# Kernel optimization log

Hardware: AMD Instinct MI355X
Metric: run time of the kernel (lower is better)

The kernel has to match this reference:

```python
import jax
import jax.numpy as jnp
from jax import lax


D_MODEL = 2048
BATCH = 4
SEQ = 8192
DEPTH = 4
DEC_BATCH = 2
DEC_SEQ = 8192

GRID_W = 64
CHUNK = 128
Q_BLOCK = 128
CONV_WIDTH = 3
D_CONV = D_MODEL // 2
D_SGU = D_MODEL // 2
SGU_GROUPS = 8
SGU_GROUP_DIM = D_SGU // SGU_GROUPS
HEAD_DIM = 128
N_Q_HEADS = D_MODEL // HEAD_DIM
N_KV_HEADS = N_Q_HEADS // 4
GQA_GROUP = N_Q_HEADS // N_KV_HEADS
D_ATTN = N_Q_HEADS * HEAD_DIM
D_KV = N_KV_HEADS * HEAD_DIM
N_BRANCH = 3
ROPE_THETA = 10000.0
ROPE_AXIS_DIM = HEAD_DIM // 2
D_FF = -(-8 * D_MODEL // (3 * 256)) * 256
SPLIT_SIZES = (D_CONV, D_CONV, D_CONV, D_SGU, D_SGU, D_ATTN, D_KV, D_KV, N_BRANCH * D_MODEL)
D_IN = 3 * D_CONV + 2 * D_SGU + D_ATTN + 2 * D_KV + N_BRANCH * D_MODEL
EPS = 1e-6


def rms_norm(x, g):
    xf = x.astype(jnp.float32)
    y = xf * lax.rsqrt(jnp.mean(xf * xf, axis=-1, keepdims=True) + EPS)
    return (y * g.astype(jnp.float32)).astype(x.dtype)


def layer_norm(x, g):
    xf = x.astype(jnp.float32)
    xc = xf - jnp.mean(xf, axis=-1, keepdims=True)
    y = xc * lax.rsqrt(jnp.mean(xc * xc, axis=-1, keepdims=True) + EPS)
    return (y * g.astype(jnp.float32)).astype(x.dtype)


def split_columns(z):
    parts = []
    start = 0
    for size in SPLIT_SIZES:
        parts.append(z[..., start:start + size])
        start += size
    return parts


def short_conv_mixer(b_gate, c_gate, x_in, conv_w):
    h = c_gate * x_in
    s = h.shape[1]
    pad = CONV_WIDTH // 2
    hp = jnp.pad(h, ((0, 0), (pad, pad), (0, 0)))
    y = hp[:, 0:s] * conv_w[0]
    for j in range(1, CONV_WIDTH):
        y = y + hp[:, j:j + s] * conv_w[j]
    return b_gate * y


def spatial_gating(u, v, ln_g, w_s, b_s):
    bsz, s, _ = v.shape
    vn = layer_norm(v, ln_g).reshape(bsz, s // CHUNK, CHUNK, SGU_GROUPS, SGU_GROUP_DIM)
    mixed = jnp.einsum('gpq,bnqgc->bnpgc', w_s, vn) + b_s.T[None, None, :, :, None]
    return u * mixed.reshape(bsz, s, D_SGU)


def axial_rope_tables(seq_len):
    rows = seq_len // GRID_W
    row_idx = jnp.repeat(jnp.arange(rows, dtype=jnp.float32), GRID_W)
    col_idx = jnp.tile(jnp.arange(GRID_W, dtype=jnp.float32), rows)
    inv_freq = 1.0 / (ROPE_THETA ** (jnp.arange(0, ROPE_AXIS_DIM, 2, dtype=jnp.float32) / ROPE_AXIS_DIM))
    ang_row = row_idx[:, None] * inv_freq[None, :]
    ang_col = col_idx[:, None] * inv_freq[None, :]
    return (jnp.cos(ang_row), jnp.sin(ang_row), jnp.cos(ang_col), jnp.sin(ang_col))


def rotate_half_block(x, cos, sin):
    x1, x2 = jnp.split(x, 2, axis=-1)
    c = cos[None, :, None, :]
    sn = sin[None, :, None, :]
    return jnp.concatenate([x1 * c - x2 * sn, x2 * c + x1 * sn], axis=-1)


def apply_axial_rope(x, tables):
    cos_r, sin_r, cos_c, sin_c = tables
    xf = x.astype(jnp.float32)
    out = jnp.concatenate([rotate_half_block(xf[..., :ROPE_AXIS_DIM], cos_r, sin_r),
                           rotate_half_block(xf[..., ROPE_AXIS_DIM:], cos_c, sin_c)], axis=-1)
    return out.astype(x.dtype)


def gqa_attention(q, k, v):
    bsz, s = q.shape[0], q.shape[1]
    nb = s // Q_BLOCK
    scale = HEAD_DIM ** -0.5
    qb = (q * scale).reshape(bsz, nb, Q_BLOCK, N_KV_HEADS, GQA_GROUP, HEAD_DIM).transpose(1, 0, 2, 3, 4, 5)

    def one_block(qi):
        scores = jnp.einsum('bqhgd,bkhd->bhgqk', qi, k).astype(jnp.float32)
        p = jax.nn.softmax(scores, axis=-1).astype(v.dtype)
        return jnp.einsum('bhgqk,bkhd->bqhgd', p, v)

    out = lax.map(one_block, qb)
    return out.transpose(1, 0, 2, 3, 4, 5).reshape(bsz, s, D_ATTN)


def swiglu(h, w_in, w_out):
    gate, up = jnp.split(h @ w_in, 2, axis=-1)
    return (jax.nn.silu(gate) * up) @ w_out


def encoder_layer(x, tables, norm_mix, w_in, gate_bias, conv_w, sgu_ln, sgu_ws, sgu_b, q_norm, k_norm,
                  w_br_conv, w_br_sgu, w_br_attn, w_out, norm_ffn, w_ffn_in, w_ffn_out):
    bsz, s, _ = x.shape
    h = rms_norm(x, norm_mix)
    cb, cc, cx, su, sv, q, k, v, g = split_columns(h @ w_in)
    br_conv = short_conv_mixer(cb, cc, cx, conv_w) @ w_br_conv
    br_sgu = spatial_gating(su, sv, sgu_ln, sgu_ws, sgu_b) @ w_br_sgu
    q = apply_axial_rope(rms_norm(q.reshape(bsz, s, N_Q_HEADS, HEAD_DIM), q_norm), tables)
    k = apply_axial_rope(rms_norm(k.reshape(bsz, s, N_KV_HEADS, HEAD_DIM), k_norm), tables)
    v = v.reshape(bsz, s, N_KV_HEADS, HEAD_DIM)
    br_attn = gqa_attention(q, k, v) @ w_br_attn
    gates = jax.nn.sigmoid(g.reshape(bsz, s, N_BRANCH, D_MODEL) + gate_bias)
    merged = gates[:, :, 0] * br_conv + gates[:, :, 1] * br_sgu + gates[:, :, 2] * br_attn
    x = x + merged @ w_out
    return x + swiglu(rms_norm(x, norm_ffn), w_ffn_in, w_ffn_out)


def setup_inputs(seed: int = 0) -> dict:
    key = jax.random.key(seed)
    ks = jax.random.split(key, 20)

    def nrm(k, shape, scale):
        return jax.random.normal(k, shape, jnp.float32) * scale

    return {
        'x_prompt': nrm(ks[0], (BATCH, SEQ, D_MODEL), 1.0),
        'x_sample': nrm(ks[1], (DEC_BATCH, DEC_SEQ, D_MODEL), 1.0),
        'norm_mix': 1.0 + nrm(ks[2], (DEPTH, D_MODEL), 0.02),
        'w_in': nrm(ks[3], (DEPTH, D_MODEL, D_IN), D_MODEL ** -0.5),
        'gate_bias': nrm(ks[4], (DEPTH, N_BRANCH, D_MODEL), 0.01),
        'conv_w': nrm(ks[5], (DEPTH, CONV_WIDTH, D_CONV), CONV_WIDTH ** -0.5),
        'sgu_ln': 1.0 + nrm(ks[6], (DEPTH, D_SGU), 0.02),
        'sgu_ws': nrm(ks[7], (DEPTH, SGU_GROUPS, CHUNK, CHUNK), CHUNK ** -0.5),
        'sgu_b': 1.0 + nrm(ks[8], (DEPTH, SGU_GROUPS, CHUNK), 0.02),
        'q_norm': 1.0 + nrm(ks[9], (DEPTH, HEAD_DIM), 0.02),
        'k_norm': 1.0 + nrm(ks[10], (DEPTH, HEAD_DIM), 0.02),
        'w_br_conv': nrm(ks[11], (DEPTH, D_CONV, D_MODEL), D_CONV ** -0.5),
        'w_br_sgu': nrm(ks[12], (DEPTH, D_SGU, D_MODEL), D_SGU ** -0.5),
        'w_br_attn': nrm(ks[13], (DEPTH, D_ATTN, D_MODEL), D_ATTN ** -0.5),
        'w_out': nrm(ks[14], (DEPTH, D_MODEL, D_MODEL), D_MODEL ** -0.5),
        'norm_ffn': 1.0 + nrm(ks[15], (DEPTH, D_MODEL), 0.02),
        'w_ffn_in': nrm(ks[16], (DEPTH, D_MODEL, 2 * D_FF), D_MODEL ** -0.5),
        'w_ffn_out': nrm(ks[17], (DEPTH, D_FF, D_MODEL), D_FF ** -0.5),
        'norm_final': 1.0 + nrm(ks[18], (D_MODEL,), 0.02),
    }


def reference(x_prompt, x_sample, norm_mix, w_in, gate_bias, conv_w, sgu_ln, sgu_ws, sgu_b, q_norm, k_norm,
              w_br_conv, w_br_sgu, w_br_attn, w_out, norm_ffn, w_ffn_in, w_ffn_out, norm_final):
    def trunk(x):
        tables = axial_rope_tables(x.shape[1])
        for l in range(DEPTH):
            x = encoder_layer(x, tables, norm_mix[l], w_in[l], gate_bias[l], conv_w[l], sgu_ln[l], sgu_ws[l],
                              sgu_b[l], q_norm[l], k_norm[l], w_br_conv[l], w_br_sgu[l], w_br_attn[l],
                              w_out[l], norm_ffn[l], w_ffn_in[l], w_ffn_out[l])
        return rms_norm(x, norm_final)

    y_prompt = trunk(x_prompt)
    y_sample = trunk(x_sample)
    return (y_prompt, y_sample)
```

## Files before the change

kernel.hip:

```cpp
#include <hip/hip_runtime.h>
#ifndef RELAX
#define RELAX 0
#endif
#include <cstdio>
#include <cstdint>

#define LAS __attribute__((address_space(3)))
typedef unsigned short bf16_t;
typedef short bf16x8 __attribute__((ext_vector_type(8)));
typedef short s16x4 __attribute__((ext_vector_type(4)));
typedef float f32x2 __attribute__((ext_vector_type(2)));
typedef float f32x4 __attribute__((ext_vector_type(4)));
typedef float f32x16 __attribute__((ext_vector_type(16)));
typedef unsigned u32x2 __attribute__((ext_vector_type(2)));
typedef unsigned u32x4 __attribute__((ext_vector_type(4)));

constexpr int DM = 2048, DIN = 14336, DFF = 5632, NFF2 = 11264, HD = 128, NQH = 16, NKV = 4, SEQ = 8192, DEPTH = 4;
constexpr int TG = 16384, NGRP = 3, NTOK = 49152;
constexpr int ZC_CB = 0, ZC_CC = 1024, ZC_CX = 2048, ZC_SU = 3072, ZC_SV = 4096, ZC_Q = 5120, ZC_K = 7168, ZC_V = 7680, ZC_G = 8192;
constexpr int MIXW = 4096;
constexpr float EPS = 1e-6f;

constexpr size_t MiB = (size_t)1 << 20;
constexpr size_t WS_CTL = 0, CTL_ZERO_BYTES = 64 * 1024;
// ... 173 lines not shown
    const bf16_t* base; bf16_t* xb; unsigned* ss;
    __device__ __forceinline__ void hook(Acc&, const Unit&, int, int, int, int, int) const {}
    __device__ __forceinline__ void operator()(Acc& acc, const Unit& u, int wr, int wc, int fr, int fq, const Pre& pre) const {
        int row0 = u.pm * BM + wr * 64 + fr; asm volatile("" : "+v"(row0)); const int col0 = u.pn * BM + wc * 32 + 8 * fq;
        u32x4 b[8][2];
#pragma unroll
        for (int i = 0; i < 8; ++i)
#pragma unroll
            for (int bj = 0; bj < 2; ++bj) b[i][bj] = *(const u32x4*)(base + (size_t)(row0 + (i >> 2) * HALF + (i & 3) * 16) * DM + col0 + bj * HALF);
        asm volatile("" : "+v"(b[0][0]), "+v"(b[0][1]), "+v"(b[1][0]), "+v"(b[1][1]), "+v"(b[2][0]), "+v"(b[2][1]), "+v"(b[3][0]), "+v"(b[3][1]));
        asm volatile("" : "+v"(b[4][0]), "+v"(b[4][1]), "+v"(b[5][0]), "+v"(b[5][1]), "+v"(b[6][0]), "+v"(b[6][1]), "+v"(b[7][0]), "+v"(b[7][1]));
#pragma unroll
        for (int i = 0; i < 8; ++i) { const size_t r = (size_t)(row0 + (i >> 2) * HALF + (i & 3) * 16), off = r * DM + col0; float sq = 0.f;
#pragma unroll
            for (int bj = 0; bj < 2; ++bj) { const u32x4 bb = b[i][bj];
                const f32x4 v0 = (f32x4){bf_lo(bb.x), bf_hi(bb.x), bf_lo(bb.y), bf_hi(bb.y)} + acc[i >> 2][bj][i & 3][0], v1 = (f32x4){bf_lo(bb.z), bf_hi(bb.z), bf_lo(bb.w), bf_hi(bb.w)} + acc[i >> 2][bj][i & 3][1];
                u32x4 w; w.x = cvt_pk_bf16(v0[0], v0[1]); w.y = cvt_pk_bf16(v0[2], v0[3]); w.z = cvt_pk_bf16(v1[0], v1[1]); w.w = cvt_pk_bf16(v1[2], v1[3]);
                st_b128(xb + off + bj * HALF, w);
                sq += (v0[0] * v0[0] + v0[1] * v0[1]) + (v0[2] * v0[2] + v0[3] * v0[3]) + (v1[0] * v1[0] + v1[1] * v1[1]) + (v1[2] * v1[2] + v1[3] * v1[3]); }
            sq += swz_xor<16>(sq); sq = xor32_sum(sq);
            if (fq == 0) atomic_add_u32_noret(ss + r, (unsigned)(sq * SS_SCALE + 0.5f)); }
    }
};
struct EpiMerge {
    static constexpr bool PERM = true, HOOK = true, PRE = false; static constexpr int TAIL = 8;
    __device__ __forceinline__ void prefetch(Pre&, const Unit&, int, int) const {}
    const bf16_t* zg; const float* gb; bf16_t* O;
    __device__ __forceinline__ void hook(Acc& acc, const Unit& u, int stage, int wr, int wc, int fr, int fq) const {
        int row0 = u.pm * BM + wr * 64 + fr; asm volatile("" : "+v"(row0)); const int col0 = u.pn * BM + wc * 32 + 8 * fq;
#pragma unroll
        for (int bj = 0; bj < 2; ++bj) {
            f32x4 ba[2], bb[2];
#pragma unroll
            for (int n = 0; n < 2; ++n) { ba[n] = *(const f32x4*)(gb + stage * DM + col0 + bj * HALF + 4 * n); bb[n] = *(const f32x4*)(gb + (stage + 1) * DM + col0 + bj * HALF + 4 * n); }
#pragma unroll
            for (int ai = 0; ai < 2; ++ai) { u32x4 ga[4], gv[4];
#pragma unroll
                for (int m = 0; m < 4; ++m) { const bf16_t* rowp = zg + (size_t)(row0 + ai * HALF + m * 16) * DIN + stage * DM + col0 + bj * HALF;
                    ga[m] = *(const u32x4*)rowp; gv[m] = *(const u32x4*)(rowp + DM); }
                asm volatile("" : "+v"(ga[0]), "+v"(ga[1]), "+v"(ga[2]), "+v"(ga[3]), "+v"(gv[0]), "+v"(gv[1]), "+v"(gv[2]), "+v"(gv[3]));
#pragma unroll
                for (int m = 0; m < 4; ++m)
#pragma unroll
                    for (int n = 0; n < 2; ++n)
#pragma unroll
                        for (int e = 0; e < 4; ++e) { const unsigned wa = ga[m][n * 2 + (e >> 1)], wb = gv[m][n * 2 + (e >> 1)];
                            const float xa = ((e & 1) ? bf_hi(wa) : bf_lo(wa)) + ba[n][e], xb = ((e & 1) ? bf_hi(wb) : bf_lo(wb)) + bb[n][e];
                            const float ea = fast_exp(-clampg(xa)), eb = fast_exp(-clampg(xb));
                            acc[ai][bj][m][n][e] *= (1.0f + eb) * __builtin_amdgcn_rcpf(1.0f + ea); }
                asm volatile("" ::: "memory"); }
        }
    }
    __device__ __forceinline__ void operator()(Acc& acc, const Unit& u, int wr, int wc, int fr, int fq, const Pre& pre) const {
        int row0 = u.pm * BM + wr * 64 + fr; asm volatile("" : "+v"(row0)); const int col0 = u.pn * BM + wc * 32 + 8 * fq;
#pragma unroll
        for (int bj = 0; bj < 2; ++bj) {
            f32x4 bc[2]; u32x4 gc[8];
#pragma unroll
            for (int n = 0; n < 2; ++n) bc[n] = *(const f32x4*)(gb + 2 * DM + col0 + bj * HALF + 4 * n);
#pragma unroll
            for (int i = 0; i < 8; ++i) gc[i] = *(const u32x4*)(zg + (size_t)(row0 + (i >> 2) * HALF + (i & 3) * 16) * DIN + 2 * DM + col0 + bj * HALF);
            asm volatile("" : "+v"(gc[0]), "+v"(gc[1]), "+v"(gc[2]), "+v"(gc[3]), "+v"(gc[4]), "+v"(gc[5]), "+v"(gc[6]), "+v"(gc[7]));
#pragma unroll
            for (int i = 0; i < 8; ++i) { float o[8];
#pragma unroll
                for (int n = 0; n < 2; ++n)
#pragma unroll
                    for (int e = 0; e < 4; ++e) { const unsigned wcw = gc[i][n * 2 + (e >> 1)]; const float xc = ((e & 1) ? bf_hi(wcw) : bf_lo(wcw)) + bc[n][e];
                        o[n * 4 + e] = acc[i >> 2][bj][i & 3][n][e] * __builtin_amdgcn_rcpf(1.0f + fast_exp(-clampg(xc))); }
                u32x4 w; w.x = cvt_pk_bf16(o[0], o[1]); w.y = cvt_pk_bf16(o[2], o[3]); w.z = cvt_pk_bf16(o[4], o[5]); w.w = cvt_pk_bf16(o[6], o[7]);
                st_b128(O + (size_t)(row0 + (i >> 2) * HALF + (i & 3) * 16) * DM + col0 + bj * HALF, w); }
            asm volatile("" ::: "memory");
        }
    }
};

template <class Epi, int M, int N, int K>
__device__ __forceinline__ void gemm_phase(LAS unsigned char* lds, const bf16_t* gA, const bf16_t* gBt, int G_, int c_, const Epi& E) {
    int tid = threadIdx.x; asm volatile("" : "+v"(tid));
    const int wid = __builtin_amdgcn_readfirstlane(tid >> 6), lane = tid & 63, wr = wid >> 2, wc = wid & 3, fr = lane & 15, fq = lane >> 4;
    constexpr int nt = K / BK;
// ... 135 lines not shown
  { auto rr = __builtin_amdgcn_permlane32_swap(__float_as_uint(ps), __float_as_uint(ps), false, false);
    ps = __uint_as_float(rr[0]) + __uint_as_float(rr[1]); }
  l_reg = l_reg * alpha + ps;
#define PK8(P, BASE, OUT) do { u32x4 w = {cvt_pk_bf16(P[BASE + 0], P[BASE + 1]), cvt_pk_bf16(P[BASE + 2], P[BASE + 3]), cvt_pk_bf16(P[BASE + 4], P[BASE + 5]), cvt_pk_bf16(P[BASE + 6], P[BASE + 7])}; \
    OUT = *reinterpret_cast<bf16x8*>(&w); } while (0)
  PK8(p0, 0, pa0); PK8(p0, 8, pa1); PK8(p1, 0, pa2); PK8(p1, 8, pa3);
#undef PK8
}
__device__ __forceinline__ void qkt(f32x16& p0, f32x16& p1, const char* Ks, const bf16x8* qr, int r32, int hi) {
  p0 = f32x16{}; p1 = f32x16{};
#pragma unroll
  for (int d0 = 0; d0 < 8; ++d0) { int cb = (d0 * 16 + hi * 8) * 2;
    bf16x8 b0 = *reinterpret_cast<const bf16x8*>(Ks + KSWZ(r32, cb));
    bf16x8 b1 = *reinterpret_cast<const bf16x8*>(Ks + KSWZ(32 + r32, cb));
    p0 = __builtin_amdgcn_mfma_f32_32x32x16_bf16(b0, qr[d0], p0, 0, 0, 0);
    p1 = __builtin_amdgcn_mfma_f32_32x32x16_bf16(b1, qr[d0], p1, 0, 0, 0); }
}
__device__ __forceinline__ int v_st(int k, int c) { const int kk = (k & ~0xC) | ((k & 4) << 1) | ((k & 8) >> 1); return ((kk >> 3) * 4 + (c >> 5)) * 512 + ((kk & 7) * 32 + (c & 31)) * 2; }
__device__ __forceinline__ int v_rd_base(int lane) { return ((lane & 3) << 3) | (((lane >> 2) & 3) << 6) | (((lane >> 4) & 1) << 5) | (((lane >> 5) & 1) << 8); }
constexpr int v_rd_off(int d0, int ks, int half) { return d0 * 512 + ks * 4096 + half * 2048; }
template <int OFF> __device__ __forceinline__ s16x4 tr_read(int vb) {
  s16x4 r; asm volatile("ds_read_b64_tr_b16 %0, %1 offset:%2" : "=&v"(r) : "v"(vb), "i"(OFF) : "memory"); return r;
}
template <int D0> __device__ __forceinline__ void pv_one(f32x16& od, int vb, bf16x8 pa0, bf16x8 pa1, bf16x8 pa2, bf16x8 pa3) {
  const s16x4 l0 = tr_read<v_rd_off(D0, 0, 0)>(vb), h0 = tr_read<v_rd_off(D0, 0, 1)>(vb), l1 = tr_read<v_rd_off(D0, 1, 0)>(vb), h1 = tr_read<v_rd_off(D0, 1, 1)>(vb);
  const s16x4 l2 = tr_read<v_rd_off(D0, 2, 0)>(vb), h2 = tr_read<v_rd_off(D0, 2, 1)>(vb), l3 = tr_read<v_rd_off(D0, 3, 0)>(vb), h3 = tr_read<v_rd_off(D0, 3, 1)>(vb);
  asm volatile("s_waitcnt lgkmcnt(0)" ::: "memory"); SBAR();
#define PK(L, H) (bf16x8){L[0], L[1], L[2], L[3], H[0], H[1], H[2], H[3]}
  od = __builtin_amdgcn_mfma_f32_32x32x16_bf16(pa0, PK(l0, h0), od, 0, 0, 0);
  od = __builtin_amdgcn_mfma_f32_32x32x16_bf16(pa1, PK(l1, h1), od, 0, 0, 0);
  od = __builtin_amdgcn_mfma_f32_32x32x16_bf16(pa2, PK(l2, h2), od, 0, 0, 0);
  od = __builtin_amdgcn_mfma_f32_32x32x16_bf16(pa3, PK(l3, h3), od, 0, 0, 0);
#undef PK
}
__device__ __forceinline__ void pv_d0(f32x16* o, int vb, bf16x8 pa0, bf16x8 pa1, bf16x8 pa2, bf16x8 pa3) {
  pv_one<0>(o[0], vb, pa0, pa1, pa2, pa3); pv_one<1>(o[1], vb, pa0, pa1, pa2, pa3); pv_one<2>(o[2], vb, pa0, pa1, pa2, pa3); pv_one<3>(o[3], vb, pa0, pa1, pa2, pa3);
}

constexpr int RSLOT = 16384, LDS_KR = 0, LDS_VR = 3 * RSLOT, LDS_WS2 = 6 * RSLOT;
__device__ __forceinline__ void qkt_l(f32x16& p0, f32x16& p1, const LAS unsigned char* Ks, const bf16x8* qr, int r32, int hi) {
  p0 = f32x16{}; p1 = f32x16{};
#pragma unroll
  for (int d0 = 0; d0 < 8; ++d0) { int cb = (d0 * 16 + hi * 8) * 2;
    bf16x8 b0 = *reinterpret_cast<const LAS bf16x8*>(Ks + KSWZ(r32, cb));
    bf16x8 b1 = *reinterpret_cast<const LAS bf16x8*>(Ks + KSWZ(32 + r32, cb));
    p0 = __builtin_amdgcn_mfma_f32_32x32x16_bf16(b0, qr[d0], p0, 0, 0, 0);
    p1 = __builtin_amdgcn_mfma_f32_32x32x16_bf16(b1, qr[d0], p1, 0, 0, 0); }
}
__device__ __forceinline__ void attn_dense_body_dma(const bf16_t* __restrict__ Qb, const char* __restrict__ Kt, const char* __restrict__ Vt, bf16_t* __restrict__ Ob, int NT, LAS unsigned char* lds,
                                                    const float* __restrict__ qn, const f32x2* __restrict__ rope_row, const f32x2* __restrict__ rope_col, int pos0) {
  int tid = threadIdx.x; asm volatile("" : "+v"(tid));
  const int wid = __builtin_amdgcn_readfirstlane(tid >> 6), lane = tid & 63, r32 = lane & 31, hi = lane >> 5;
  LAS float* ws = (LAS float*)(lds + LDS_WS2) + wid * 64; LAS float* li_l = ws; LAS float* al_l = ws + 32;
  const unsigned dma_l = (unsigned)wid * 1024u;
  const unsigned dma_v = dma_l + (unsigned)lane * 16u;
  const unsigned ldsb = (unsigned)(uintptr_t)lds + dma_l;
#define DMA_PIECE(goff, gbase, ldst) do { asm volatile("s_mov_b32 m0, %2\n\ts_nop 0\n\tglobal_load_lds_dwordx4 %0, %1" :: "v"(goff), "s"(gbase), "s"(ldst) : "memory"); } while (0)
#define DMA_TILE(t, s) do { _Pragma("unroll") for (int _i = 0; _i < 2; ++_i) { \
    DMA_PIECE(dma_v + _i * 8192, Kt + (size_t)(t) * RSLOT, ldsb + (unsigned)(LDS_KR + (s) * RSLOT + _i * 8192)); \
    DMA_PIECE(dma_v + _i * 8192, Vt + (size_t)(t) * RSLOT, ldsb + (unsigned)(LDS_VR + (s) * RSLOT + _i * 8192)); } } while (0)
#define TILE_BAR() do { asm volatile("s_waitcnt vmcnt(0)" ::: "memory"); __builtin_amdgcn_s_barrier(); asm volatile("" ::: "memory"); } while (0)
  DMA_TILE(0, 0);
  float m_reg = -1e30f, l_reg = 0; f32x16 o[4] = {}; bf16x8 qr[8];
  const bf16_t* Qw = Qb + (long)(wid * QBLK + r32) * LDQ + hi * 8;
  {
    u32x4 raw[8];
// ... 114 lines not shown
#pragma unroll
      for (int j = 0; j < 4; ++j) { y[d0][2 * j] = bf_lo(raw[d0][j]); y[d0][2 * j + 1] = bf_hi(raw[d0][j]); ss += y[d0][2 * j] * y[d0][2 * j] + y[d0][2 * j + 1] * y[d0][2 * j + 1]; }
    ss = xor32_sum(ss);
    const float rstd = (SCALE * 1.4426950408889634f) / sqrtf(ss * (1.0f / 128.0f) + EPS);
#pragma unroll
    for (int d0 = 0; d0 < 8; ++d0) { const f32x4 g0 = *(const f32x4*)(qn + d0 * 16 + hi * 8), g1 = *(const f32x4*)(qn + d0 * 16 + hi * 8 + 4);
#pragma unroll
      for (int j = 0; j < 4; ++j) { y[d0][j] *= rstd * g0[j]; y[d0][4 + j] *= rstd * g1[j]; } }
    const int pos = pos0 + wid * QBLK + r32;
#pragma unroll
    for (int blk = 0; blk < 2; ++blk) { const f32x2* tab = blk ? (rope_col + (pos & 63) * 32) : (rope_row + (pos >> 6) * 32);
#pragma unroll
      for (int dd = 0; dd < 2; ++dd) { const f32x4* tp = (const f32x4*)(tab + dd * 16 + hi * 8); const int da = 4 * blk + dd, db = da + 2;
#pragma unroll
        for (int j2 = 0; j2 < 4; ++j2) { const f32x4 cs = tp[j2];
          { const float x1 = y[da][2 * j2], x2 = y[db][2 * j2]; y[da][2 * j2] = x1 * cs[0] - x2 * cs[1]; y[db][2 * j2] = x2 * cs[0] + x1 * cs[1]; }
          { const float x1 = y[da][2 * j2 + 1], x2 = y[db][2 * j2 + 1]; y[da][2 * j2 + 1] = x1 * cs[2] - x2 * cs[3]; y[db][2 * j2 + 1] = x2 * cs[2] + x1 * cs[3]; } } } }
#pragma unroll
    for (int d0 = 0; d0 < 8; ++d0) { u32x4 w = {cvt_pk_bf16(y[d0][0], y[d0][1]), cvt_pk_bf16(y[d0][2], y[d0][3]), cvt_pk_bf16(y[d0][4], y[d0][5]), cvt_pk_bf16(y[d0][6], y[d0][7])};
      qr[d0] = *reinterpret_cast<bf16x8*>(&w); }
  }
  const int vrb = (int)(uintptr_t)(lds + LDS_VR) + v_rd_base(lane);
#define NEXT_SLOT(s) ((s) == 2 ? 0 : (s) + 1)
  f32x16 pA0, pA1, pB0, pB1; bf16x8 pa0, pa1, pa2, pa3;
  if (wid >= 4) __builtin_amdgcn_s_setprio(1);
  TILE_BAR();
  DMA_TILE(1, 1);
  qkt_l(pA0, pA1, lds + LDS_KR, qr, r32, hi); expA(pA0);
  int sk = 1, sv = 0;
  for (int j = 1; j + 1 < NT; j += 2) {
    TILE_BAR(); { const int sn = NEXT_SLOT(sk); DMA_TILE(j + 1, sn); }
    SBAR(); qkt_l(pB0, pB1, lds + LDS_KR + sk * RSLOT, qr, r32, hi);
    expB_pack(pA0, pA1, l_reg, pa0, pa1, pa2, pa3); SBAR();
    pv_d0(o, vrb + sv * RSLOT, pa0, pa1, pa2, pa3); expA(pB0);
    sv = sk; sk = NEXT_SLOT(sk);
    TILE_BAR(); if (j + 2 < NT) { const int sn = NEXT_SLOT(sk); DMA_TILE(j + 2, sn); }
    SBAR(); qkt_l(pA0, pA1, lds + LDS_KR + sk * RSLOT, qr, r32, hi);
    expB_pack(pB0, pB1, l_reg, pa0, pa1, pa2, pa3); SBAR();
    pv_d0(o, vrb + sv * RSLOT, pa0, pa1, pa2, pa3); expA(pA0);
    sv = sk; sk = NEXT_SLOT(sk);
  }
  TILE_BAR();
  SBAR(); qkt_l(pB0, pB1, lds + LDS_KR + sk * RSLOT, qr, r32, hi);
  expB_pack(pA0, pA1, l_reg, pa0, pa1, pa2, pa3); SBAR();
  pv_d0(o, vrb + sv * RSLOT, pa0, pa1, pa2, pa3); expA(pB0);
  expB_pack(pB0, pB1, l_reg, pa0, pa1, pa2, pa3); SBAR();
  pv_d0(o, vrb + sk * RSLOT, pa0, pa1, pa2, pa3);
  __builtin_amdgcn_s_setprio(0);
  l_reg = xor32_sum(l_reg);
  if (hi == 0) li_l[r32] = l_reg; asm volatile("s_waitcnt lgkmcnt(0)" ::: "memory");
  float rli[16];
#pragma unroll
  for (int r = 0; r < 16; ++r) rli[r] = __builtin_amdgcn_rcpf(li_l[crow(r, hi)]);
  bf16_t* Ow = Ob + (long)(wid * QBLK) * LDO;
#pragma unroll
  for (int r = 0; r < 16; ++r) { int orow = crow(r, hi);
#pragma unroll
    for (int d0 = 0; d0 < 4; ++d0) Ow[(long)orow * LDO + d0 * 32 + r32] = (bf16_t)(cvt_pk_bf16(o[d0][r] * rli[r], 0.f) & 0xffffu); }
#undef DMA_TILE
#undef DMA_PIECE
#undef TILE_BAR
#undef NEXT_SLOT
}
}

struct Args {
    const float* x_prompt; const float* x_sample; const float* norm_mix; const float* w_in; const float* gate_bias; const float* conv_w; const float* sgu_ln; const float* sgu_ws;
    const float* sgu_b; const float* q_norm; const float* k_norm; const float* w_br_conv; const float* w_br_sgu; const float* w_br_attn; const float* w_out; const float* norm_ffn;
    const float* w_ffn_in; const float* w_ffn_out; const float* norm_final; float* out; unsigned char* ws;
};
#define GASQ __attribute__((address_space(1)))
struct ArgsD {
    const GASQ float* x_prompt; const GASQ float* x_sample; const GASQ float* norm_mix; const GASQ float* w_in; const GASQ float* gate_bias; const GASQ float* conv_w; const GASQ float* sgu_ln; const GASQ float* sgu_ws;
    const GASQ float* sgu_b; const GASQ float* q_norm; const GASQ float* k_norm; const GASQ float* w_br_conv; const GASQ float* w_br_sgu; const GASQ float* w_br_attn; const GASQ float* w_out; const GASQ float* norm_ffn;
    const GASQ float* w_ffn_in; const GASQ float* w_ffn_out; const GASQ float* norm_final; GASQ float* out; GASQ unsigned char* ws;
};
static_assert(sizeof(ArgsD) == sizeof(Args), "ArgsD mirrors Args");
#define ARG(f) ((decltype(Args::f))(a->f))
typedef const __attribute__((address_space(4))) ArgsD* KArgs;
__device__ __forceinline__ KArgs kargs() { KArgs p = (KArgs)__builtin_amdgcn_kernarg_segment_ptr(); asm volatile("" : "+s"(p)); return p; }
// ... 147 lines not shown
#pragma unroll
            for (int i = 0; i < 4; ++i) { const int pid = tid + 512 * i, q = pid >> 4, c8 = (pid & 15) * 8; const u32x4 w = wv[i]; const f32x2 st = stat[q];
                const f32x4 g0 = *(const f32x4*)(sgu_ln + g * 128 + c8), g1 = *(const f32x4*)(sgu_ln + g * 128 + c8 + 4);
                u32x4 o; o.x = cvt_pk_bf16((bf_lo(w.x) - st.x) * st.y * g0.x, (bf_hi(w.x) - st.x) * st.y * g0.y); o.y = cvt_pk_bf16((bf_lo(w.y) - st.x) * st.y * g0.z, (bf_hi(w.y) - st.x) * st.y * g0.w);
                o.z = cvt_pk_bf16((bf_lo(w.z) - st.x) * st.y * g1.x, (bf_hi(w.z) - st.x) * st.y * g1.y); o.w = cvt_pk_bf16((bf_lo(w.w) - st.x) * st.y * g1.z, (bf_hi(w.w) - st.x) * st.y * g1.w);
                *(LAS u32x4*)(lds + (q >> 6) * 16384 + att::v_st(q & 63, c8)) = o; }
            LDS_WAIT(); __syncthreads();
            f32x16 o0 = {}, o1 = {};
#pragma unroll
            for (int tl = 0; tl < 2; ++tl) { const int vb = (int)(uintptr_t)(lds + tl * 16384) + att::v_rd_base(lane) + dd * 1024;
                att::pv_one<0>(o0, vb, pa[tl][0], pa[tl][1], pa[tl][2], pa[tl][3]); att::pv_one<1>(o1, vb, pa[tl][0], pa[tl][1], pa[tl][2], pa[tl][3]); }
            const float* bs = sgu_b + g * 128 + 32 * pb;
#pragma unroll
            for (int r = 0; r < 16; ++r) { const int p = att::crow(r, hi); const float bias = bs[p]; LAS float* orow = ot + (32 * pb + p) * 132 + 64 * dd + r32;
                orow[0] = o0[r] + bias; orow[32] = o1[r] + bias; }
            LDS_WAIT(); __syncthreads();
#pragma unroll
            for (int i = 0; i < 4; ++i) { const int pid = tid + 512 * i, q = pid >> 4, c8 = (pid & 15) * 8; const u32x4 u = wu[i];
                const f32x4 m0 = *(const LAS f32x4*)(ot + q * 132 + c8), m1 = *(const LAS f32x4*)(ot + q * 132 + c8 + 4);
                u32x4 o; o.x = cvt_pk_bf16(bf_lo(u.x) * m0[0], bf_hi(u.x) * m0[1]); o.y = cvt_pk_bf16(bf_lo(u.y) * m0[2], bf_hi(u.y) * m0[3]);
                o.z = cvt_pk_bf16(bf_lo(u.z) * m1[0], bf_hi(u.z) * m1[1]); o.w = cvt_pk_bf16(bf_lo(u.w) * m1[2], bf_hi(u.w) * m1[3]);
                *(u32x4*)(MIXb + (size_t)(R0 + q) * MIXW + 1024 + g * 128 + c8) = o; }
            LDS_WAIT(); __syncthreads(); }
    }
}

__device__ __forceinline__ void phase_conv_k(int layer, int grp) {
    KArgs a = kargs(); const int tid = opaque_tid(), lane = tid & 63, wave = __builtin_amdgcn_readfirstlane(tid >> 6);
    const int gw = blockIdx.x * 8 + wave, NGW = gridDim.x * 8;
    unsigned char* ws = ARG(ws); bf16_t* Zb = (bf16_t*)(ws + WS_Z); bf16_t* MIXb = (bf16_t*)(ws + WS_MIX);
    const f32x2* rope_row = (const f32x2*)(ws + WS_ROPE); const f32x2* rope_col = rope_row + 128 * 32; char* KT = (char*)(ws + WS_KT); char* VT = (char*)(ws + WS_VT);
    const float* conv_w = ARG(conv_w) + (size_t)layer * 3 * 1024; const float* k_norm = ARG(k_norm) + layer * 128;
    { unsigned* SS = (unsigned*)(ws + WS_SS);
      for (int i = blockIdx.x * 512 + tid; i < TG; i += gridDim.x * 512) { __hip_atomic_store(SS + (size_t)grp * TG + i, 0u, __ATOMIC_RELAXED, __HIP_MEMORY_SCOPE_AGENT); __hip_atomic_store(SS + (size_t)3 * TG + i, 0u, __ATOMIC_RELAXED, __HIP_MEMORY_SCOPE_AGENT); } }
    for (int item = gw; item < (TG / 4) * 2; item += NGW) { const int blk = item >> 1, hf = item & 1, t0 = blk * 4, s0 = t0 & (SEQ - 1), c0 = hf * 512 + lane * 8;
        u32x4 cc[6], cx[6], cb[4];
#pragma unroll
        for (int i = 0; i < 6; ++i) { int row = t0 - 1 + i; row = (i == 0 && s0 == 0) ? t0 : row; row = (i == 5 && s0 == SEQ - 4) ? t0 + 3 : row;
            cc[i] = *(const u32x4*)(Zb + (size_t)row * DIN + ZC_CC + c0); cx[i] = *(const u32x4*)(Zb + (size_t)row * DIN + ZC_CX + c0); }
#pragma unroll
        for (int i = 0; i < 4; ++i) cb[i] = *(const u32x4*)(Zb + (size_t)(t0 + i) * DIN + ZC_CB + c0);
        const f32x4 wa0 = *(const f32x4*)(conv_w + c0), wa1 = *(const f32x4*)(conv_w + c0 + 4), wb0 = *(const f32x4*)(conv_w + 1024 + c0), wb1 = *(const f32x4*)(conv_w + 1024 + c0 + 4),
                    wc0 = *(const f32x4*)(conv_w + 2048 + c0), wc1 = *(const f32x4*)(conv_w + 2048 + c0 + 4);
        const float m0 = (s0 == 0) ? 0.f : 1.f, m5 = (s0 == SEQ - 4) ? 0.f : 1.f;
        float h[6][8];
#pragma unroll
        for (int i = 0; i < 6; ++i) { const float mk = (i == 0) ? m0 : (i == 5) ? m5 : 1.f;
#pragma unroll
            for (int j = 0; j < 4; ++j) { h[i][2 * j] = bf_lo(cc[i][j]) * bf_lo(cx[i][j]) * mk; h[i][2 * j + 1] = bf_hi(cc[i][j]) * bf_hi(cx[i][j]) * mk; } }
#pragma unroll
        for (int i = 0; i < 4; ++i) { float y[8];
#pragma unroll
            for (int j = 0; j < 4; ++j) { y[j] = wa0[j] * h[i][j] + wb0[j] * h[i + 1][j] + wc0[j] * h[i + 2][j]; y[4 + j] = wa1[j] * h[i][4 + j] + wb1[j] * h[i + 1][4 + j] + wc1[j] * h[i + 2][4 + j]; }
            u32x4 o; o.x = cvt_pk_bf16(bf_lo(cb[i].x) * y[0], bf_hi(cb[i].x) * y[1]); o.y = cvt_pk_bf16(bf_lo(cb[i].y) * y[2], bf_hi(cb[i].y) * y[3]);
            o.z = cvt_pk_bf16(bf_lo(cb[i].z) * y[4], bf_hi(cb[i].z) * y[5]); o.w = cvt_pk_bf16(bf_lo(cb[i].w) * y[6], bf_hi(cb[i].w) * y[7]);
            *(u32x4*)(MIXb + (size_t)(t0 + i) * MIXW + c0) = o; }
    }
    const int l16 = lane & 15; const bool first = (l16 & 4) == 0;
    const f32x4 kn0 = *(const f32x4*)(k_norm + l16 * 8), kn1 = *(const f32x4*)(k_norm + l16 * 8 + 4);
    for (int blk = gw; blk < TG / 4; blk += NGW) { const int t0 = blk * 4, s0 = t0 & (SEQ - 1);
        u32x4 kx[4], vx[4]; f32x4 cs[4][4];
#pragma unroll
        for (int i = 0; i < 4; ++i) { kx[i] = *(const u32x4*)(Zb + (size_t)(t0 + i) * DIN + ZC_K + lane * 8); vx[i] = *(const u32x4*)(Zb + (size_t)(t0 + i) * DIN + ZC_V + lane * 8); const int pos = s0 + i;
            const f32x4* tab = (const f32x4*)((l16 < 8) ? (rope_row + (pos >> 6) * 32 + (l16 & 3) * 8) : (rope_col + (pos & 63) * 32 + (l16 & 3) * 8));
#pragma unroll
            for (int j = 0; j < 4; ++j) cs[i][j] = tab[j]; }
#pragma unroll
// ... 30 lines not shown
      gk = fmaxf(gk, swz_xor<1>(gk)); gk = fmaxf(gk, swz_xor<2>(gk)); gk = fmaxf(gk, swz_xor<4>(gk)); gk = fmaxf(gk, swz_xor<8>(gk)); gk = fmaxf(gk, swz_xor<16>(gk));
      { auto r = __builtin_amdgcn_permlane32_swap(__float_as_uint(gq), __float_as_uint(gq), false, false); gq = fmaxf(__uint_as_float(r[0]), __uint_as_float(r[1])); }
      { auto r = __builtin_amdgcn_permlane32_swap(__float_as_uint(gk), __float_as_uint(gk), false, false); gk = fmaxf(__uint_as_float(r[0]), __uint_as_float(r[1])); }
      const float bound = att::SCALE * 1.4426950408889634f * 128.0f * gq * gk;
      maxfree = __builtin_amdgcn_readfirstlane(bound < 100.0f ? 1 : 0) != 0; }
    for (int u = blockIdx.x; u < 1024; u += gridDim.x) { const int i = u >> 8, cc = u & 255, pair = cc & 7, qb = cc >> 3, b = pair >> 2, kvh = pair & 3, h = kvh * 4 + i;
        const size_t img = (size_t)((b * NKV + kvh) * 128) * 16384;
        if (maxfree) att::attn_body_maxfree(Zb + ((size_t)b * SEQ + (size_t)qb * 256) * DIN + ZC_Q + h * HD, KT + img, VT + img,
                                 MIXb + ((size_t)b * SEQ + (size_t)qb * 256) * MIXW + 2048 + h * HD, SEQ / 64, lds, qn, rope_row, rope_col, qb * 256);
        else att::attn_dense_body_dma(Zb + ((size_t)b * SEQ + (size_t)qb * 256) * DIN + ZC_Q + h * HD, KT + img, VT + img,
                                 MIXb + ((size_t)b * SEQ + (size_t)qb * 256) * MIXW + 2048 + h * HD, SEQ / 64, lds, qn, rope_row, rope_col, qb * 256);
        asm volatile("s_waitcnt lgkmcnt(0)" ::: "memory"); __builtin_amdgcn_s_barrier(); asm volatile("" ::: "memory"); }
}

#ifndef PH_MASK
#define PH_MASK 0xFFFF
#endif
#define PH(n) constexpr ((PH_MASK >> (n)) & 1)
#ifndef REP_MASK
#define REP_MASK 0
#endif
#define REP(n) constexpr ((REP_MASK >> (n)) & 1)

__global__ void __launch_bounds__(512, 2) fwd_kernel(Args a_unused) {
    extern __shared__ __attribute__((aligned(16))) unsigned char lds_raw[];
    LAS unsigned char* lds = (LAS unsigned char*)lds_raw;
    for (int u = threadIdx.x; u < (LDS_BYTES - LDSCTL_OFF) / 4; u += 512) ((LAS unsigned*)(lds + LDSCTL_OFF))[u] = 0u;
    __syncthreads();
    XcdBarrier bar = xcd_barrier_post((unsigned*)(((unsigned char*)kargs()->ws) + WS_CTL), (volatile LAS unsigned*)(lds + LDSCTL_OFF + 64));

    if PH(0) phase_prologue(lds);
    xcd_barrier(bar);

    for (int layer = 0; layer < DEPTH; ++layer) {
        for (int grp = 0; grp < NGRP; ++grp) {
            if PH(2) { KArgs a = kargs(); unsigned char* ws = ARG(ws); pg8::EpiBf16 E{(bf16_t*)(ws + WS_Z), DIN, (const unsigned*)(ws + WS_SS) + (size_t)grp * TG};
                pg8::gemm_phase<pg8::EpiBf16, TG, DIN, DM>(lds, (const bf16_t*)(ws + WS_XBA) + (size_t)grp * TG * DM, (const bf16_t*)(ws + WS_WIN) + (size_t)layer * DIN * DM, gridDim.x, blockIdx.x, E); }
            xcd_barrier(bar);
            if PH(3) { phase_sgu(layer, lds); phase_conv_k(layer, grp); }
            xcd_barrier(bar);
            if PH(4) phase_attention(layer, lds);
            xcd_barrier(bar);
            if PH(5) { KArgs a = kargs(); unsigned char* ws = ARG(ws); pg8::EpiMerge E{(const bf16_t*)(ws + WS_Z) + ZC_G, ARG(gate_bias) + (size_t)layer * 3 * DM, (bf16_t*)(ws + WS_MRG)};
                pg8::gemm_phase<pg8::EpiMerge, TG, DM, MIXW>(lds, (const bf16_t*)(ws + WS_MIX), (const bf16_t*)(ws + WS_WBR) + (size_t)layer * DM * MIXW, gridDim.x, blockIdx.x, E); }
            xcd_barrier(bar);
            if PH(6) { KArgs a = kargs(); unsigned char* ws = ARG(ws);
                pg8::EpiResidSS E{(const bf16_t*)(ws + WS_XBA) + (size_t)grp * TG * DM, (bf16_t*)(ws + WS_H), (unsigned*)(ws + WS_SS) + (size_t)3 * TG};
                pg8::gemm_phase<pg8::EpiResidSS, TG, DM, DM>(lds, (const bf16_t*)(ws + WS_MRG), (const bf16_t*)(ws + WS_WOUT) + (size_t)layer * DM * DM, gridDim.x, blockIdx.x, E); }
            xcd_barrier(bar);
            if PH(8) { KArgs a = kargs(); unsigned char* ws = ARG(ws); pg8::EpiSwiGLU E{(bf16_t*)(ws + WS_ACT), DFF, (const unsigned*)(ws + WS_SS) + (size_t)3 * TG};
                pg8::gemm_phase<pg8::EpiSwiGLU, TG, NFF2, DM>(lds, (const bf16_t*)(ws + WS_H), (const bf16_t*)(ws + WS_WFI) + (size_t)layer * NFF2 * DM, gridDim.x, blockIdx.x, E); }
            xcd_barrier(bar);
            if PH(9) { KArgs a = kargs(); unsigned char* ws = ARG(ws);
                pg8::EpiResidSS E{(const bf16_t*)(ws + WS_H), (bf16_t*)(ws + WS_XBA) + (size_t)grp * TG * DM, (unsigned*)(ws + WS_SS) + (size_t)grp * TG};
                pg8::gemm_phase<pg8::EpiResidSS, TG, DM, DFF>(lds, (const bf16_t*)(ws + WS_ACT), (const bf16_t*)(ws + WS_WFO) + (size_t)layer * DM * DFF, gridDim.x, blockIdx.x, E); }
            xcd_barrier(bar);
        }
    }

    if PH(10) {
        KArgs a = kargs(); const int tid = opaque_tid(), lane = tid & 63, wave = __builtin_amdgcn_readfirstlane(tid >> 6);
        const int gw = blockIdx.x * 8 + wave, NGW = gridDim.x * 8; float* out = ARG(out); const bf16_t* XBA = (const bf16_t*)(ARG(ws) + WS_XBA);
        const f32x4* gr = (const f32x4*)ARG(norm_final) + 2 * lane; f32x4 gv[8];
#pragma unroll
        for (int j = 0; j < 4; ++j) { gv[2 * j] = gr[128 * j]; gv[2 * j + 1] = gr[128 * j + 1]; }
        for (int m = gw; m < NTOK; m += NGW) {
            const u32x4* xr = (const u32x4*)(XBA + (size_t)m * DM) + lane; f32x4 v[8]; float ss = 0.f;
#pragma unroll
            for (int j = 0; j < 4; ++j) { const u32x4 b = xr[64 * j]; v[2 * j] = (f32x4){bf_lo(b.x), bf_hi(b.x), bf_lo(b.y), bf_hi(b.y)}; v[2 * j + 1] = (f32x4){bf_lo(b.z), bf_hi(b.z), bf_lo(b.w), bf_hi(b.w)}; }
#pragma unroll
            for (int j = 0; j < 8; ++j) ss += (v[j].x * v[j].x + v[j].y * v[j].y) + (v[j].z * v[j].z + v[j].w * v[j].w);
            const float rstd = 1.0f / sqrtf(wave_sum(ss) * (1.0f / DM) + EPS);
            f32x4* orow = (f32x4*)(out + (size_t)m * DM) + 2 * lane;
#pragma unroll
            for (int j = 0; j < 4; ++j) { orow[128 * j] = v[2 * j] * rstd * gv[2 * j]; orow[128 * j + 1] = v[2 * j + 1] * rstd * gv[2 * j + 1]; }
        }
    }
}

extern "C" void kernel_launch(void* const* d_in, const int* in_sizes, int n_in, void* d_out, int out_size, void* d_ws, size_t ws_size, hipStream_t stream) {
    static int grid = 0;
    if (grid == 0) {
        if (n_in != 19 || out_size != NTOK * DM || ws_size < WS_END) { fprintf(stderr, "kernel_launch: unexpected shapes: n_in %d out %d ws %zu (need %zu)\n", n_in, out_size, ws_size, (size_t)WS_END); grid = -1; return; }
        int dev = 0, cus = 0, per_cu = 0;
        if (hipGetDevice(&dev) != hipSuccess || hipDeviceGetAttribute(&cus, hipDeviceAttributeMultiprocessorCount, dev) != hipSuccess) { fprintf(stderr, "kernel_launch: device query failed\n"); grid = -1; return; }
        if (hipFuncSetAttribute((const void*)fwd_kernel, hipFuncAttributeMaxDynamicSharedMemorySize, LDS_BYTES) != hipSuccess) { fprintf(stderr, "kernel_launch: hipFuncSetAttribute failed\n"); grid = -1; return; }
        if (hipOccupancyMaxActiveBlocksPerMultiprocessor(&per_cu, (const void*)fwd_kernel, 512, LDS_BYTES) != hipSuccess || per_cu < 1) { fprintf(stderr, "kernel_launch: occupancy query says %d blocks per CU\n", per_cu); }
        (void)hipGetLastError();
        grid = cus;
    }
// ... 13 lines not shown
```

Measured before the change: 36.65 ms.

## Interleave next group's in-proj/conv/attention with previous group's FFN, pipeline PV LDS reads

The persistent-kernel phase loop is software-pipelined so that the out-proj, FFN-in and FFN-out GEMMs of the previous token group share barrier intervals with the in-proj, SGU/conv and attention phases of the next group. This cuts the number of grid-wide barriers per group and lets independent phases fill each other's tail idle time. The clearing of the shared sum-of-squares buffer moves into the attention phase to match the new order. Separately, attention's PV step now double-buffers transposed V reads against MFMAs with partial lgkmcnt waits, and the merge epilogue's sigmoid uses exp2 with the log2e factor pre-folded into the bias. The main risk is a race on shared workspace (SS, H, ACT) between the overlapped phases.

```diff
diff --git a/kernel.hip b/kernel.hip
--- a/kernel.hip
+++ b/kernel.hip
@@ -229,7 +229,7 @@
         for (int bj = 0; bj < 2; ++bj) {
             f32x4 ba[2], bb[2];
 #pragma unroll
-            for (int n = 0; n < 2; ++n) { ba[n] = *(const f32x4*)(gb + stage * DM + col0 + bj * HALF + 4 * n); bb[n] = *(const f32x4*)(gb + (stage + 1) * DM + col0 + bj * HALF + 4 * n); }
+            for (int n = 0; n < 2; ++n) { ba[n] = *(const f32x4*)(gb + stage * DM + col0 + bj * HALF + 4 * n) * -1.4426950408889634f; bb[n] = *(const f32x4*)(gb + (stage + 1) * DM + col0 + bj * HALF + 4 * n) * -1.4426950408889634f; }
 #pragma unroll
             for (int ai = 0; ai < 2; ++ai) { u32x4 ga[4], gv[4];
 #pragma unroll
@@ -242,8 +242,9 @@
                     for (int n = 0; n < 2; ++n)
 #pragma unroll
                         for (int e = 0; e < 4; ++e) { const unsigned wa = ga[m][n * 2 + (e >> 1)], wb = gv[m][n * 2 + (e >> 1)];
-                            const float xa = ((e & 1) ? bf_hi(wa) : bf_lo(wa)) + ba[n][e], xb = ((e & 1) ? bf_hi(wb) : bf_lo(wb)) + bb[n][e];
-                            const float ea = fast_exp(-clampg(xa)), eb = fast_exp(-clampg(xb));
+                            const float ta = __builtin_fmaf((e & 1) ? bf_hi(wa) : bf_lo(wa), -1.4426950408889634f, ba[n][e]), tb = __builtin_fmaf((e & 1) ? bf_hi(wb) : bf_lo(wb), -1.4426950408889634f, bb[n][e]);
+                            constexpr float GCLH = 30.0f * 1.4426950408889634f;
+                            const float ea = __builtin_amdgcn_exp2f(fminf(fmaxf(ta, -GCLH), GCLH)), eb = __builtin_amdgcn_exp2f(fminf(fmaxf(tb, -GCLH), GCLH));
                             acc[ai][bj][m][n][e] *= (1.0f + eb) * __builtin_amdgcn_rcpf(1.0f + ea); }
                 asm volatile("" ::: "memory"); }
         }
@@ -445,6 +446,29 @@
   od = __builtin_amdgcn_mfma_f32_32x32x16_bf16(pa2, PK(l2, h2), od, 0, 0, 0);
   od = __builtin_amdgcn_mfma_f32_32x32x16_bf16(pa3, PK(l3, h3), od, 0, 0, 0);
 #undef PK
+}
+struct VFrag { s16x4 l0, h0, l1, h1, l2, h2, l3, h3; };
+template <int D0> __device__ __forceinline__ void v_rd8(VFrag& f, int vb) {
+  f.l0 = tr_read<v_rd_off(D0, 0, 0)>(vb); f.h0 = tr_read<v_rd_off(D0, 0, 1)>(vb); f.l1 = tr_read<v_rd_off(D0, 1, 0)>(vb); f.h1 = tr_read<v_rd_off(D0, 1, 1)>(vb);
+  f.l2 = tr_read<v_rd_off(D0, 2, 0)>(vb); f.h2 = tr_read<v_rd_off(D0, 2, 1)>(vb); f.l3 = tr_read<v_rd_off(D0, 3, 0)>(vb); f.h3 = tr_read<v_rd_off(D0, 3, 1)>(vb);
+}
+__device__ __forceinline__ void v_mma4(f32x16& od, const VFrag& f, bf16x8 pa0, bf16x8 pa1, bf16x8 pa2, bf16x8 pa3) {
+#define PK(L, H) (bf16x8){L[0], L[1], L[2], L[3], H[0], H[1], H[2], H[3]}
+  od = __builtin_amdgcn_mfma_f32_32x32x16_bf16(pa0, PK(f.l0, f.h0), od, 0, 0, 0);
+  od = __builtin_amdgcn_mfma_f32_32x32x16_bf16(pa1, PK(f.l1, f.h1), od, 0, 0, 0);
+  od = __builtin_amdgcn_mfma_f32_32x32x16_bf16(pa2, PK(f.l2, f.h2), od, 0, 0, 0);
+  od = __builtin_amdgcn_mfma_f32_32x32x16_bf16(pa3, PK(f.l3, f.h3), od, 0, 0, 0);
+#undef PK
+}
+__device__ __forceinline__ void pv_d0_pipe(f32x16* o, int vb, bf16x8 pa0, bf16x8 pa1, bf16x8 pa2, bf16x8 pa3) {
+  VFrag fa, fb;
+  SBAR(); v_rd8<0>(fa, vb); v_rd8<1>(fb, vb);
+  asm volatile("s_waitcnt lgkmcnt(8)" ::: "memory"); SBAR(); v_mma4(o[0], fa, pa0, pa1, pa2, pa3); SBAR();
+  v_rd8<2>(fa, vb);
+  asm volatile("s_waitcnt lgkmcnt(8)" ::: "memory"); SBAR(); v_mma4(o[1], fb, pa0, pa1, pa2, pa3); SBAR();
+  v_rd8<3>(fb, vb);
+  asm volatile("s_waitcnt lgkmcnt(8)" ::: "memory"); SBAR(); v_mma4(o[2], fa, pa0, pa1, pa2, pa3); SBAR();
+  asm volatile("s_waitcnt lgkmcnt(0)" ::: "memory"); SBAR(); v_mma4(o[3], fb, pa0, pa1, pa2, pa3);
 }
 __device__ __forceinline__ void pv_d0(f32x16* o, int vb, bf16x8 pa0, bf16x8 pa1, bf16x8 pa2, bf16x8 pa3) {
   pv_one<0>(o[0], vb, pa0, pa1, pa2, pa3); pv_one<1>(o[1], vb, pa0, pa1, pa2, pa3); pv_one<2>(o[2], vb, pa0, pa1, pa2, pa3); pv_one<3>(o[3], vb, pa0, pa1, pa2, pa3);
@@ -625,20 +649,20 @@
     TILE_BAR(); { const int sn = NEXT_SLOT(sk); DMA_TILE(j + 1, sn); }
     SBAR(); qkt_l(pB0, pB1, lds + LDS_KR + sk * RSLOT, qr, r32, hi);
     expB_pack(pA0, pA1, l_reg, pa0, pa1, pa2, pa3); SBAR();
-    pv_d0(o, vrb + sv * RSLOT, pa0, pa1, pa2, pa3); expA(pB0);
+    pv_d0_pipe(o, vrb + sv * RSLOT, pa0, pa1, pa2, pa3); expA(pB0);
     sv = sk; sk = NEXT_SLOT(sk);
     TILE_BAR(); if (j + 2 < NT) { const int sn = NEXT_SLOT(sk); DMA_TILE(j + 2, sn); }
     SBAR(); qkt_l(pA0, pA1, lds + LDS_KR + sk * RSLOT, qr, r32, hi);
     expB_pack(pB0, pB1, l_reg, pa0, pa1, pa2, pa3); SBAR();
-    pv_d0(o, vrb + sv * RSLOT, pa0, pa1, pa2, pa3); expA(pA0);
+    pv_d0_pipe(o, vrb + sv * RSLOT, pa0, pa1, pa2, pa3); expA(pA0);
     sv = sk; sk = NEXT_SLOT(sk);
   }
   TILE_BAR();
   SBAR(); qkt_l(pB0, pB1, lds + LDS_KR + sk * RSLOT, qr, r32, hi);
   expB_pack(pA0, pA1, l_reg, pa0, pa1, pa2, pa3); SBAR();
-  pv_d0(o, vrb + sv * RSLOT, pa0, pa1, pa2, pa3); expA(pB0);
+  pv_d0_pipe(o, vrb + sv * RSLOT, pa0, pa1, pa2, pa3); expA(pB0);
   expB_pack(pB0, pB1, l_reg, pa0, pa1, pa2, pa3); SBAR();
-  pv_d0(o, vrb + sk * RSLOT, pa0, pa1, pa2, pa3);
+  pv_d0_pipe(o, vrb + sk * RSLOT, pa0, pa1, pa2, pa3);
   __builtin_amdgcn_s_setprio(0);
   l_reg = xor32_sum(l_reg);
   if (hi == 0) li_l[r32] = l_reg; asm volatile("s_waitcnt lgkmcnt(0)" ::: "memory");
@@ -852,7 +876,7 @@
     const f32x2* rope_row = (const f32x2*)(ws + WS_ROPE); const f32x2* rope_col = rope_row + 128 * 32; char* KT = (char*)(ws + WS_KT); char* VT = (char*)(ws + WS_VT);
     const float* conv_w = ARG(conv_w) + (size_t)layer * 3 * 1024; const float* k_norm = ARG(k_norm) + layer * 128;
     { unsigned* SS = (unsigned*)(ws + WS_SS);
-      for (int i = blockIdx.x * 512 + tid; i < TG; i += gridDim.x * 512) { __hip_atomic_store(SS + (size_t)grp * TG + i, 0u, __ATOMIC_RELAXED, __HIP_MEMORY_SCOPE_AGENT); __hip_atomic_store(SS + (size_t)3 * TG + i, 0u, __ATOMIC_RELAXED, __HIP_MEMORY_SCOPE_AGENT); } }
+      for (int i = blockIdx.x * 512 + tid; i < TG; i += gridDim.x * 512) __hip_atomic_store(SS + (size_t)grp * TG + i, 0u, __ATOMIC_RELAXED, __HIP_MEMORY_SCOPE_AGENT); }
     for (int item = gw; item < (TG / 4) * 2; item += NGW) { const int blk = item >> 1, hf = item & 1, t0 = blk * 4, s0 = t0 & (SEQ - 1), c0 = hf * 512 + lane * 8;
         u32x4 cc[6], cx[6], cb[4];
 #pragma unroll
@@ -949,30 +973,33 @@
     if PH(0) phase_prologue(lds);
     xcd_barrier(bar);
 
-    for (int layer = 0; layer < DEPTH; ++layer) {
-        for (int grp = 0; grp < NGRP; ++grp) {
-            if PH(2) { KArgs a = kargs(); unsigned char* ws = ARG(ws); pg8::EpiBf16 E{(bf16_t*)(ws + WS_Z), DIN, (const unsigned*)(ws + WS_SS) + (size_t)grp * TG};
-                pg8::gemm_phase<pg8::EpiBf16, TG, DIN, DM>(lds, (const bf16_t*)(ws + WS_XBA) + (size_t)grp * TG * DM, (const bf16_t*)(ws + WS_WIN) + (size_t)layer * DIN * DM, gridDim.x, blockIdx.x, E); }
-            xcd_barrier(bar);
-            if PH(3) { phase_sgu(layer, lds); phase_conv_k(layer, grp); }
-            xcd_barrier(bar);
-            if PH(4) phase_attention(layer, lds);
-            xcd_barrier(bar);
-            if PH(5) { KArgs a = kargs(); unsigned char* ws = ARG(ws); pg8::EpiMerge E{(const bf16_t*)(ws + WS_Z) + ZC_G, ARG(gate_bias) + (size_t)layer * 3 * DM, (bf16_t*)(ws + WS_MRG)};
+    for (int j = -1; j < DEPTH * NGRP; ++j) {
+        const bool old_ok = j >= 0, new_ok = j + 1 < DEPTH * NGRP;
+        const int jo = old_ok ? j : 0, jn = new_ok ? j + 1 : 0;
+        const int lo = jo / NGRP, go = jo - lo * NGRP, layer = jn / NGRP, grp = jn - layer * NGRP;
+        if (old_ok) { if PH(6) { KArgs a = kargs(); unsigned char* ws = ARG(ws);
+                pg8::EpiResidSS E{(const bf16_t*)(ws + WS_XBA) + (size_t)go * TG * DM, (bf16_t*)(ws + WS_H), (unsigned*)(ws + WS_SS) + (size_t)3 * TG};
+                pg8::gemm_phase<pg8::EpiResidSS, TG, DM, DM>(lds, (const bf16_t*)(ws + WS_MRG), (const bf16_t*)(ws + WS_WOUT) + (size_t)lo * DM * DM, gridDim.x, blockIdx.x, E); }
+            __syncthreads(); }
+        if (new_ok) { if PH(2) { KArgs a = kargs(); unsigned char* ws = ARG(ws); pg8::EpiBf16 E{(bf16_t*)(ws + WS_Z), DIN, (const unsigned*)(ws + WS_SS) + (size_t)grp * TG};
+                pg8::gemm_phase<pg8::EpiBf16, TG, DIN, DM>(lds, (const bf16_t*)(ws + WS_XBA) + (size_t)grp * TG * DM, (const bf16_t*)(ws + WS_WIN) + (size_t)layer * DIN * DM, gridDim.x, blockIdx.x, E); } }
+        xcd_barrier(bar);
+        if (old_ok) { if PH(8) { KArgs a = kargs(); unsigned char* ws = ARG(ws); pg8::EpiSwiGLU E{(bf16_t*)(ws + WS_ACT), DFF, (const unsigned*)(ws + WS_SS) + (size_t)3 * TG};
+                pg8::gemm_phase<pg8::EpiSwiGLU, TG, NFF2, DM>(lds, (const bf16_t*)(ws + WS_H), (const bf16_t*)(ws + WS_WFI) + (size_t)lo * NFF2 * DM, gridDim.x, blockIdx.x, E); }
+            __syncthreads(); }
+        if (new_ok) { if PH(3) { phase_sgu(layer, lds); phase_conv_k(layer, grp); } }
+        xcd_barrier(bar);
+        if (old_ok) { if PH(9) { KArgs a = kargs(); unsigned char* ws = ARG(ws);
+                pg8::EpiResidSS E{(const bf16_t*)(ws + WS_H), (bf16_t*)(ws + WS_XBA) + (size_t)go * TG * DM, (unsigned*)(ws + WS_SS) + (size_t)go * TG};
+                pg8::gemm_phase<pg8::EpiResidSS, TG, DM, DFF>(lds, (const bf16_t*)(ws + WS_ACT), (const bf16_t*)(ws + WS_WFO) + (size_t)lo * DM * DFF, gridDim.x, blockIdx.x, E); }
+            __syncthreads(); }
+        if (new_ok) { if PH(4) { { KArgs a = kargs(); unsigned* SS3 = (unsigned*)(ARG(ws) + WS_SS) + (size_t)3 * TG; const int tid = opaque_tid();
+                  for (int i = blockIdx.x * 512 + tid; i < TG; i += gridDim.x * 512) __hip_atomic_store(SS3 + i, 0u, __ATOMIC_RELAXED, __HIP_MEMORY_SCOPE_AGENT); }
+                phase_attention(layer, lds); } }
+        xcd_barrier(bar);
+        if (new_ok) { if PH(5) { KArgs a = kargs(); unsigned char* ws = ARG(ws); pg8::EpiMerge E{(const bf16_t*)(ws + WS_Z) + ZC_G, ARG(gate_bias) + (size_t)layer * 3 * DM, (bf16_t*)(ws + WS_MRG)};
                 pg8::gemm_phase<pg8::EpiMerge, TG, DM, MIXW>(lds, (const bf16_t*)(ws + WS_MIX), (const bf16_t*)(ws + WS_WBR) + (size_t)layer * DM * MIXW, gridDim.x, blockIdx.x, E); }
-            xcd_barrier(bar);
-            if PH(6) { KArgs a = kargs(); unsigned char* ws = ARG(ws);
-                pg8::EpiResidSS E{(const bf16_t*)(ws + WS_XBA) + (size_t)grp * TG * DM, (bf16_t*)(ws + WS_H), (unsigned*)(ws + WS_SS) + (size_t)3 * TG};
-                pg8::gemm_phase<pg8::EpiResidSS, TG, DM, DM>(lds, (const bf16_t*)(ws + WS_MRG), (const bf16_t*)(ws + WS_WOUT) + (size_t)layer * DM * DM, gridDim.x, blockIdx.x, E); }
-            xcd_barrier(bar);
-            if PH(8) { KArgs a = kargs(); unsigned char* ws = ARG(ws); pg8::EpiSwiGLU E{(bf16_t*)(ws + WS_ACT), DFF, (const unsigned*)(ws + WS_SS) + (size_t)3 * TG};
-                pg8::gemm_phase<pg8::EpiSwiGLU, TG, NFF2, DM>(lds, (const bf16_t*)(ws + WS_H), (const bf16_t*)(ws + WS_WFI) + (size_t)layer * NFF2 * DM, gridDim.x, blockIdx.x, E); }
-            xcd_barrier(bar);
-            if PH(9) { KArgs a = kargs(); unsigned char* ws = ARG(ws);
-                pg8::EpiResidSS E{(const bf16_t*)(ws + WS_H), (bf16_t*)(ws + WS_XBA) + (size_t)grp * TG * DM, (unsigned*)(ws + WS_SS) + (size_t)grp * TG};
-                pg8::gemm_phase<pg8::EpiResidSS, TG, DM, DFF>(lds, (const bf16_t*)(ws + WS_ACT), (const bf16_t*)(ws + WS_WFO) + (size_t)layer * DM * DFF, gridDim.x, blockIdx.x, E); }
-            xcd_barrier(bar);
-        }
+            xcd_barrier(bar); }
     }
 
     if PH(10) {
```

Result: no change. 36.42 ms, median of 3 (-0.6%).
